# Kernel optimization log

Measured on AMD Instinct MI355X. Metric: run time of the kernel, lower is better.

The kernel has to match this reference:

```python
"""One inference step of a hybrid decoder trunk (DEPTH layers) for a prompt group and a sample group that share the same weights.

Each layer has two sub-layers, each with sandwich RMSNorm and adaLN (shift/scale/gate) from a per-sequence conditioning vector c:
  1) a parallel head-group token mixer. ONE combined input projection W_in: D -> [u_A | v_A | B | C | h] (5*1024 columns).
     Group A (8 heads x 128) is a chunked gMLP spatial-gating unit: u * (tril(W_s[head]) v_norm + b[head]) over chunks of 128 positions.
     Group B (8 channel groups x 128) is a short gated convolution: B * causal_dwconv3(C * h).
     Each group's output is RMSNormed with its own gain, the two are concatenated and passed through ONE output projection W_out.
  2) a gated ConvFFN: up-projection -> causal depthwise conv (width 3) -> silu(gate) * value -> down-projection.

Inputs:
  x_prompt (BATCH, SEQ, D_MODEL), x_sample (DEC_BATCH, DEC_SEQ, D_MODEL)
  state_conv_mix (DEC_BATCH, DEPTH, 2, W_B)        last 2 rows of the conv input C*h per layer
  state_conv_ffn (DEC_BATCH, DEPTH, 2, 2*D_FF)     last 2 up-projected rows per layer
  c_prompt (BATCH, D_MODEL), c_sample (DEC_BATCH, D_MODEL), then weights stacked over DEPTH.
Returns the tuple
  (y_prompt (BATCH, SEQ, D_MODEL),
   y_sample (DEC_BATCH, DEC_SEQ, D_MODEL),
   new_conv_mix_prompt (BATCH, DEPTH, 2, W_B),
   new_conv_mix_sample (DEC_BATCH, DEPTH, 2, W_B),
   new_conv_ffn_prompt (BATCH, DEPTH, 2, 2*D_FF),
   new_conv_ffn_sample (DEC_BATCH, DEPTH, 2, 2*D_FF),
   chunk_v_prompt (BATCH, DEPTH, rows of last open chunk, W_A),
   chunk_v_sample (DEC_BATCH, DEPTH, rows of last open chunk, W_A)).
The chunk mixer takes no state input: the sample tokens start a new 128-aligned chunk at position PAST_LEN.
"""
import jax, jax.numpy as jnp
from jax import lax

D_MODEL = 2048
BATCH = 4
SEQ = 2048
DEPTH = 4
DEC_BATCH = 128
DEC_SEQ = 8

CHUNK = 128
N_HEADS_A = 8
HEAD_DIM_A = 128
W_A = N_HEADS_A * HEAD_DIM_A
W_B = D_MODEL - W_A
CONV_W = 3
D_FF = 5632
N_MOD = 6
IN_COLS = 2 * W_A + 3 * W_B
EPS = 1e-6


def rmsnorm(x, g):
    xf = x.astype(jnp.float32)
    y = xf * lax.rsqrt(jnp.mean(xf * xf, axis=-1, keepdims=True) + EPS)
    return (y * g.astype(jnp.float32)).astype(x.dtype)


def causal_conv3(x, past, w, b=None):
    """Depthwise causal conv of width 3 over positions.
    x: (B, T, C), past: (B, 2, C) previous inputs, w: (3, C).
    y[t] = w0*x[t-2] + w1*x[t-1] + w2*x[t] (+ b). Returns y and the last 2 input rows."""
    xp = jnp.concatenate([past.astype(x.dtype), x], axis=1)
    y = w[0] * xp[:, :-2] + w[1] * xp[:, 1:-1] + w[2] * xp[:, 2:]
    if b is not None:
        y = y + b
    return y, xp[:, -(CONV_W - 1):]


def chunk_spatial_gate(z, g_v, w_s, b_s):
    """gMLP spatial gating per head over 128-position chunks aligned with the segment start.
    z: (B, T, 2*W_A) = gelu(channel projection); w_s: (N_HEADS_A, CHUNK, CHUNK); b_s: (N_HEADS_A, CHUNK).
    out[t] = u[t] * (sum_{s<=t in chunk} W_s[t,s] v_norm[s] + b[t]).
    Returns out (B, T, W_A) and v_norm rows of the last (open) chunk."""
    bsz, t_len, _ = z.shape
    u, v = z[..., :W_A], z[..., W_A:]
    v = rmsnorm(v, g_v)
    blk = CHUNK if t_len >= CHUNK else t_len
    n_c = -(-t_len // blk)
    t_pad = n_c * blk
    vp = jnp.pad(v, ((0, 0), (0, t_pad - t_len), (0, 0)))
    vp = vp.reshape(bsz, n_c, blk, N_HEADS_A, HEAD_DIM_A)
    mask = jnp.tril(jnp.ones((blk, blk), dtype=bool))
    w = jnp.where(mask[None], w_s[:, :blk, :blk], jnp.zeros((), w_s.dtype))
    mixed = jnp.einsum('hts,bnshd->bnthd', w, vp)
    mixed = mixed + jnp.transpose(b_s[:, :blk])[None, None, :, :, None]
    mixed = mixed.reshape(bsz, t_pad, W_A)[:, :t_len]
    start = ((t_len - 1) // CHUNK) * CHUNK
    return u * mixed, v[:, start:]


def layer(x, c, past_mix, past_ffn, w_ada, b_ada, g_pre_mix, g_post_mix, g_pre_ffn, g_post_ffn,
          w_in, g_v, w_spatial, b_spatial, w_conv_mix, g_out_a, g_out_b, w_out,
          w_up, w_conv_ffn, b_conv_ffn, w_down):
    mod = jax.nn.silu(c) @ w_ada + b_ada
    sh1, sc1, gt1, sh2, sc2, gt2 = jnp.split(mod[:, None, :], N_MOD, axis=-1)

    h = rmsnorm(x, g_pre_mix) * (1 + sc1) + sh1
    proj = h @ w_in
    z_a = proj[..., :2 * W_A]
    gate_b = proj[..., 2 * W_A:2 * W_A + W_B]
    gate_c = proj[..., 2 * W_A + W_B:2 * W_A + 2 * W_B]
    h_b = proj[..., 2 * W_A + 2 * W_B:]
    out_a, v_rows = chunk_spatial_gate(jax.nn.gelu(z_a), g_v, w_spatial, b_spatial)
    conv_out, new_mix = causal_conv3(gate_c * h_b, past_mix, w_conv_mix)
    out_b = gate_b * conv_out
    merged = jnp.concatenate([rmsnorm(out_a, g_out_a), rmsnorm(out_b, g_out_b)], axis=-1) @ w_out
    x = x + gt1 * rmsnorm(merged, g_post_mix)

    h = rmsnorm(x, g_pre_ffn) * (1 + sc2) + sh2
    up = h @ w_up
    up_c, new_ffn = causal_conv3(up, past_ffn, w_conv_ffn, b_conv_ffn)
    ff = (jax.nn.silu(up_c[..., :D_FF]) * up_c[..., D_FF:]) @ w_down
    x = x + gt2 * rmsnorm(ff, g_post_ffn)
    return x, new_mix, new_ffn, v_rows


def run_trunk(x, c, past_mix, past_ffn, w_ada, b_ada, g_pre_mix, g_post_mix, g_pre_ffn, g_post_ffn,
              w_in, g_v, w_spatial, b_spatial, w_conv_mix, g_out_a, g_out_b, w_out,
              w_up, w_conv_ffn, b_conv_ffn, w_down):
    """past_mix: (B, DEPTH, 2, W_B), past_ffn: (B, DEPTH, 2, 2*D_FF)."""
    mixes, ffns, vrows = [], [], []
    for l in range(DEPTH):
        x, nm, nf, vr = layer(x, c, past_mix[:, l], past_ffn[:, l], w_ada[l], b_ada[l],
                              g_pre_mix[l], g_post_mix[l], g_pre_ffn[l], g_post_ffn[l],
                              w_in[l], g_v[l], w_spatial[l], b_spatial[l], w_conv_mix[l],
                              g_out_a[l], g_out_b[l], w_out[l],
                              w_up[l], w_conv_ffn[l], b_conv_ffn[l], w_down[l])
        mixes.append(nm)
        ffns.append(nf)
        vrows.append(vr)
    return x, jnp.stack(mixes, axis=1), jnp.stack(ffns, axis=1), jnp.stack(vrows, axis=1)


def setup_inputs(seed: int = 0) -> dict:
    key = jax.random.key(seed)
    ks = jax.random.split(key, 26)
    f32 = jnp.float32
    nrm = lambda k, shape, s: jax.random.normal(k, shape, f32) * s
    gain = lambda k, shape: 1.0 + 0.05 * jax.random.normal(k, shape, f32)
    return {
        "x_prompt": nrm(ks[0], (BATCH, SEQ, D_MODEL), 1.0),
        "x_sample": nrm(ks[1], (DEC_BATCH, DEC_SEQ, D_MODEL), 1.0),
        "state_conv_mix": nrm(ks[2], (DEC_BATCH, DEPTH, CONV_W - 1, W_B), 1.0),
        "state_conv_ffn": nrm(ks[3], (DEC_BATCH, DEPTH, CONV_W - 1, 2 * D_FF), 1.0),
        "c_prompt": nrm(ks[4], (BATCH, D_MODEL), 1.0),
        "c_sample": nrm(ks[5], (DEC_BATCH, D_MODEL), 1.0),
        "w_ada": nrm(ks[6], (DEPTH, D_MODEL, N_MOD * D_MODEL), 0.5 * D_MODEL ** -0.5),
        "b_ada": nrm(ks[7], (DEPTH, N_MOD * D_MODEL), 0.02),
        "g_pre_mix": gain(ks[8], (DEPTH, D_MODEL)),
        "g_post_mix": gain(ks[9], (DEPTH, D_MODEL)),
        "g_pre_ffn": gain(ks[10], (DEPTH, D_MODEL)),
        "g_post_ffn": gain(ks[11], (DEPTH, D_MODEL)),
        "w_in": nrm(ks[12], (DEPTH, D_MODEL, IN_COLS), D_MODEL ** -0.5),
        "g_v": gain(ks[13], (DEPTH, W_A)),
        "w_spatial": nrm(ks[14], (DEPTH, N_HEADS_A, CHUNK, CHUNK), 0.5 * CHUNK ** -0.5),
        "b_spatial": 1.0 + nrm(ks[15], (DEPTH, N_HEADS_A, CHUNK), 0.02),
        "w_conv_mix": nrm(ks[16], (DEPTH, CONV_W, W_B), CONV_W ** -0.5),
        "g_out_a": gain(ks[17], (DEPTH, W_A)),
        "g_out_b": gain(ks[18], (DEPTH, W_B)),
        "w_out": nrm(ks[19], (DEPTH, W_A + W_B, D_MODEL), (W_A + W_B) ** -0.5),
        "w_up": nrm(ks[20], (DEPTH, D_MODEL, 2 * D_FF), D_MODEL ** -0.5),
        "w_conv_ffn": nrm(ks[21], (DEPTH, CONV_W, 2 * D_FF), CONV_W ** -0.5),
        "b_conv_ffn": nrm(ks[22], (DEPTH, 2 * D_FF), 0.02),
        "w_down": nrm(ks[23], (DEPTH, D_FF, D_MODEL), D_FF ** -0.5),
    }


def reference(x_prompt, x_sample, state_conv_mix, state_conv_ffn, c_prompt, c_sample,
              w_ada, b_ada, g_pre_mix, g_post_mix, g_pre_ffn, g_post_ffn,
              w_in, g_v, w_spatial, b_spatial, w_conv_mix, g_out_a, g_out_b, w_out,
              w_up, w_conv_ffn, b_conv_ffn, w_down):
    weights = (w_ada, b_ada, g_pre_mix, g_post_mix, g_pre_ffn, g_post_ffn,
               w_in, g_v, w_spatial, b_spatial, w_conv_mix, g_out_a, g_out_b, w_out,
               w_up, w_conv_ffn, b_conv_ffn, w_down)
    bp = x_prompt.shape[0]
    zero_mix = jnp.zeros((bp, DEPTH, CONV_W - 1, W_B), x_prompt.dtype)
    zero_ffn = jnp.zeros((bp, DEPTH, CONV_W - 1, 2 * D_FF), x_prompt.dtype)
    y_prompt, mix_p, ffn_p, vrows_p = run_trunk(x_prompt, c_prompt, zero_mix, zero_ffn, *weights)
    y_sample, mix_s, ffn_s, vrows_s = run_trunk(x_sample, c_sample, state_conv_mix, state_conv_ffn, *weights)
    return (y_prompt, y_sample, mix_p, mix_s, ffn_p, ffn_s, vrows_p, vrows_s)
```

## Files before the change

### kernel.hip

```cpp
#include <hip/hip_runtime.h>
#include <cstdio>
#include <cstdint>
#ifndef MK_PER_PHASE
#define MK_PER_PHASE 0
#endif
#ifndef REP_GEMM
#define REP_GEMM 1
#endif
#ifndef REP_PRO
#define REP_PRO 1
#endif
#ifndef REP_MIX
#define REP_MIX 1
#endif
#ifndef REP_CONV
#define REP_CONV 1
#endif
#define GG0(...) for (int _r = 0; _r < REP_GEMM; ++_r) { __VA_ARGS__ }
#define GG1(...) for (int _r = 0; _r < REP_GEMM; ++_r) { __VA_ARGS__ }
#define GG2(...) for (int _r = 0; _r < REP_GEMM; ++_r) { __VA_ARGS__ }
#define GG3(...) for (int _r = 0; _r < REP_GEMM; ++_r) { __VA_ARGS__ }
#define GG4(...) for (int _r = 0; _r < REP_GEMM; ++_r) { __VA_ARGS__ }
#define T0(...) for (int _r = 0; _r < REP_PRO; ++_r) { __VA_ARGS__; }
#define T1(...) __VA_ARGS__
#define T2(...) for (int _r = 0; _r < REP_MIX; ++_r) { __VA_ARGS__; }
#define T3(...) __VA_ARGS__
#define T4(...) for (int _r = 0; _r < REP_CONV; ++_r) { __VA_ARGS__; }
#define T5(...) __VA_ARGS__
#define MA(...) __VA_ARGS__
#define MB(...) __VA_ARGS__
namespace pg8 {
#define PG8_LAS __attribute__((address_space(3)))
typedef unsigned short bf16_t;
typedef short bf16x8 __attribute__((ext_vector_type(8)));
typedef float f32x4 __attribute__((ext_vector_type(4)));
typedef unsigned u32x4 __attribute__((ext_vector_type(4)));
constexpr int BM = 256, BK = 64, HALF = 128, HTB = HALF * BK * 2  , STAGE_BYTES = 8 * HTB, NXCD = 8, WGM = 8;

__host__ __device__ __forceinline__ int lds_byte(int r, int c) { const int st = (r >> 4) * 2 + (c >> 5), rr = r & 15, cc = c & 31, ob = rr * 64 + cc * 2; return st * 1024 + (ob ^ (((ob >> 9) & 1) << 5)); }
__host__ __device__ __forceinline__ void stage_rc(int b, int& R, int& C) { const int st = b / 1024, sb = b % 1024, swz = sb ^ (((sb >> 9) & 1) << 5); R = (st >> 1) * 16 + swz / 64; C = (st & 1) * 32 + (swz % 64) / 2; }
__host__ __device__ __forceinline__ int perm32(int rho) { const int n = rho >> 4, i = rho & 15; return 8 * (i >> 2) + 4 * n + (i & 3); }

struct Unit { int pm, pn, ks; };
struct Gemm { const bf16_t* A; const bf16_t* Bt; int M, N, K; };

struct StaticOrder {
    int nM, nN, nwg, G, c, KT;
    __host__ __device__ void init(int M, int N, int K, int G_, int c_) { nM = M / BM; nN = N / BM; nwg = nM * nN; G = G_; c = c_; KT = K / BK; }
    __host__ __device__ bool next(int i, Unit& u) const {
        const long L = (long)i * G + c; if (L >= nwg) return false;
        int wgid = (int)L; { const int q = nwg / NXCD, r = nwg % NXCD, xcd = wgid % NXCD, off = wgid / NXCD; wgid = (xcd < r ? xcd * (q + 1) : r * (q + 1) + (xcd - r) * q) + off; }
        const int nig = WGM * nN, gid = wgid / nig, fm = gid * WGM, gsz = (nM - fm) < WGM ? (nM - fm) : WGM;
        u.pm = fm + ((wgid % nig) % gsz); u.pn = (wgid % nig) / gsz; u.ks = -1; return true;
    }
    __device__ __forceinline__ int k0(const Unit&) const { return 0; }
    __device__ __forceinline__ int nt(const Unit&) const { return KT; }
    __device__ __forceinline__ void a_ready(const Unit&) const {}
    __device__ __forceinline__ void done(const Unit&) const {}
};
struct SplitOrder {
    int G, c, KB;
    __host__ __device__ void init(int K, int G_, int c_) { G = G_; c = c_; KB = K / 128; }
    __host__ __device__ bool next(int i, Unit& u) const {
        const int L = i * G + c; if (L >= 512) return false;
        if (L < 256) { const int x = L & 7, j = L >> 3; u.pm = 4 * x + (j >> 3); u.pn = j & 7; u.ks = -1; }
        else { const int Ls = L - 256, j = Ls >> 3; u.pm = 32 + (j >> 3); u.pn = j & 7; u.ks = Ls & 7; }
        return true;
    }
    __device__ __forceinline__ int k0(const Unit& u) const { const int base = KB >> 3, rem = KB & 7; return u.ks < 0 ? 0 : 128 * (u.ks * base + (u.ks < rem ? u.ks : rem)); }
    __device__ __forceinline__ int nt(const Unit& u) const { const int base = KB >> 3, rem = KB & 7; return u.ks < 0 ? 2 * KB : 2 * (base + (u.ks < rem ? 1 : 0)); }
    __device__ __forceinline__ void a_ready(const Unit&) const {}
    __device__ __forceinline__ void done(const Unit&) const {}
};

__device__ __forceinline__ unsigned cvt_pk_bf16(float lo, float hi) { unsigned r; asm volatile("v_cvt_pk_bf16_f32 %0, %1, %2" : "=v"(r) : "v"(lo), "v"(hi)); return r; }
typedef float f32x2 __attribute__((ext_vector_type(2)));
__device__ __forceinline__ float gelu_tanh(float x) {
    const float z = x * (1.5957691216f + 0.0713548163f * x * x);
    const float e = __builtin_amdgcn_exp2f(-1.4426950409f * z);
    return x * __builtin_amdgcn_rcpf(1.0f + e);
}
struct EpiBf16G {
    static constexpr bool PERM = true, AFTER_DRAIN = false;
    bf16_t* O; int ldc; int ngelu;
    __device__ __forceinline__ void operator()(const f32x4 (&acc)[2][2][4][2], const Unit& u, int wr, int wc, int fr, int fq) const {
        const int row0 = u.pm * BM + wr * 64 + fr; const int col0 = u.pn * BM + wc * 32 + 8 * fq;
        const bool act = u.pn < ngelu;
#pragma unroll
        for (int ai = 0; ai < 2; ++ai)
#pragma unroll
            for (int m = 0; m < 4; ++m) { bf16_t* rowp = O + (size_t)(row0 + ai * HALF + m * 16) * ldc + col0;
#pragma unroll
                for (int bj = 0; bj < 2; ++bj) { f32x4 v0 = acc[ai][bj][m][0], v1 = acc[ai][bj][m][1];
                    if (act) {
#pragma unroll
                        for (int j = 0; j < 4; ++j) { v0[j] = gelu_tanh(v0[j]); v1[j] = gelu_tanh(v1[j]); } }
                    u32x4 w; w.x = cvt_pk_bf16(v0[0], v0[1]); w.y = cvt_pk_bf16(v0[2], v0[3]); w.z = cvt_pk_bf16(v1[0], v1[1]); w.w = cvt_pk_bf16(v1[2], v1[3]);
                    *(u32x4*)(rowp + bj * HALF) = w; } }
    }
};
struct EpiF32 {
    static constexpr bool PERM = false, AFTER_DRAIN = false;
    float* C; int ldc; const float* bias; float* Cpart;
    __device__ __forceinline__ void operator()(const f32x4 (&acc)[2][2][4][2], const Unit& u, int wr, int wc, int fr, int fq) const {
        const int row0 = u.pm * BM + wr * 64 + fr, col0 = u.pn * BM + wc * 32 + 4 * fq;
        float* Cb = u.ks < 0 ? C : Cpart + (ptrdiff_t)(u.ks * 1024 - 32 * BM) * ldc;
        f32x4 bv[2][2];
#pragma unroll
        for (int bj = 0; bj < 2; ++bj)
#pragma unroll
            for (int n = 0; n < 2; ++n) bv[bj][n] = bias ? *(const f32x4*)(bias + col0 + bj * HALF + n * 16) : (f32x4){0.f, 0.f, 0.f, 0.f};
#pragma unroll
        for (int ai = 0; ai < 2; ++ai)
#pragma unroll
            for (int m = 0; m < 4; ++m) { float* rowp = Cb + (size_t)(row0 + ai * HALF + m * 16) * ldc + col0;
#pragma unroll
                for (int bj = 0; bj < 2; ++bj)
#pragma unroll
                    for (int n = 0; n < 2; ++n) *(f32x4*)(rowp + bj * HALF + n * 16) = acc[ai][bj][m][n] + bv[bj][n]; }
    }
};
template <class Epi, class Sched, bool ALIGN_EPI = false, bool SP2 = false>
__device__ __forceinline__ void gemm_phase(PG8_LAS unsigned char* lds, const Gemm g, const Sched& S, const Epi& E) {
    int tid_ = threadIdx.x; asm volatile("" : "+v"(tid_));
    const int tid = tid_, wid = __builtin_amdgcn_readfirstlane(tid >> 6), lane = tid & 63, wr = wid >> 2, wc = wid & 3, fr = lane & 15, fq = lane >> 4;
    const int K = g.K;
    unsigned voffA[2], voffB[2];
#pragma unroll
    for (int i = 0; i < 2; ++i) { int R, C; stage_rc(tid * 16 + i * 8192, R, C); const int Rb = Epi::PERM ? ((R & ~31) + perm32(R & 31)) : R;
        voffA[i] = (unsigned)(R * K + C) * 2u; voffB[i] = (unsigned)(Rb * K + C) * 2u; }
    const size_t kstep = (size_t)(BK * 2);
    const size_t hstep = (size_t)HALF * K * 2;
    const size_t tstep = 2 * hstep;
    const unsigned ldsw = (unsigned)wid * 1024u;
    const int aoff = lds_byte(wr * 64 + fr, fq * 8), boff = lds_byte(wc * 32 + fr, fq * 8);
#define PG8_SA(b, h) (((b) * 2 + (h)) * HTB)
#define PG8_SB(b, h) ((4 + (b) * 2 + (h)) * HTB)
#define PG8_STAGE(bufoff, gbase, voff) do { _Pragma("unroll") for (int _i = 0; _i < 2; ++_i) \
        __builtin_amdgcn_global_load_lds((const unsigned*)((const char*)(gbase) + (voff)[_i]), (PG8_LAS unsigned*)(lds + (bufoff) + ldsw + _i * 8192), 16, 0, 0); } while (0)
#define PG8_LDA(dst, b, h) do { _Pragma("unroll") for (int m = 0; m < 4; ++m) _Pragma("unroll") for (int k = 0; k < 2; ++k) dst[m][k] = *(const PG8_LAS bf16x8*)(lds + PG8_SA(b, h) + aoff + m * 2048 + k * 1024); } while (0)
#define PG8_LDB(dst, b, h) do { _Pragma("unroll") for (int n = 0; n < 2; ++n) _Pragma("unroll") for (int k = 0; k < 2; ++k) dst[n][k] = *(const PG8_LAS bf16x8*)(lds + PG8_SB(b, h) + boff + n * 2048 + k * 1024); } while (0)
#define PG8_MMA(ai, bj, At, Bt) do { __builtin_amdgcn_s_setprio(1); _Pragma("unroll") for (int m = 0; m < 4; ++m) _Pragma("unroll") for (int n = 0; n < 2; ++n) _Pragma("unroll") for (int k = 0; k < 2; ++k) \
        acc[ai][bj][m][n] = __builtin_amdgcn_mfma_f32_16x16x32_bf16(Bt[n][k], At[m][k], acc[ai][bj][m][n], 0, 0, 0); __builtin_amdgcn_s_setprio(0); } while (0)
#define PG8_WAIT_V(n) asm volatile("s_waitcnt vmcnt(" #n ")" ::: "memory")
#define PG8_WAIT_L(n) asm volatile("s_waitcnt lgkmcnt(" #n ")" ::: "memory")
#define PG8_BAR __builtin_amdgcn_s_barrier()
#define PG8_SCHED __builtin_amdgcn_sched_barrier(0)
    Unit cur, nxt; int ui = 0;
    if (!S.next(0, cur)) return;
    f32x4 acc[2][2][4][2];
#pragma unroll
    for (int a = 0; a < 2; ++a)
#pragma unroll
        for (int b = 0; b < 2; ++b)
#pragma unroll
            for (int m = 0; m < 4; ++m)
#pragma unroll
                for (int n = 0; n < 2; ++n) acc[a][b][m][n] = (f32x4){0.f, 0.f, 0.f, 0.f};
    bf16x8 At[4][2], B0[2][2], B1[2][2];
    const char* cA = (const char*)g.A + (size_t)cur.pm * tstep + (size_t)S.k0(cur) * 2; const char* cB = (const char*)g.Bt + (size_t)cur.pn * tstep + (size_t)S.k0(cur) * 2;
    S.a_ready(cur);
    if constexpr (SP2) {
        PG8_STAGE(PG8_SB(0, 0), cB, voffB); PG8_STAGE(PG8_SB(0, 1), cB + hstep, voffB); PG8_STAGE(PG8_SA(0, 0), cA, voffA); PG8_STAGE(PG8_SA(0, 1), cA + hstep, voffA);
        if (wr == 1) PG8_BAR;
        PG8_WAIT_V(2); PG8_BAR;
        PG8_STAGE(PG8_SB(1, 0), cB + kstep, voffB); PG8_STAGE(PG8_SA(1, 0), cA + kstep, voffA); PG8_STAGE(PG8_SB(1, 1), cB + hstep + kstep, voffB);
        PG8_WAIT_V(6); PG8_BAR;
    } else {
        PG8_STAGE(PG8_SB(0, 0), cB, voffB); PG8_STAGE(PG8_SA(0, 0), cA, voffA); PG8_STAGE(PG8_SB(0, 1), cB + hstep, voffB); PG8_STAGE(PG8_SA(0, 1), cA + hstep, voffA);
        if (wr == 1) PG8_BAR;
        PG8_WAIT_V(4); PG8_BAR;
        PG8_STAGE(PG8_SB(1, 0), cB + kstep, voffB); PG8_STAGE(PG8_SA(1, 0), cA + kstep, voffA); PG8_STAGE(PG8_SB(1, 1), cB + hstep + kstep, voffB);
// ... 32 lines not shown
            PG8_LDB(B1, 1, 1); PG8_STAGE(PG8_SB(1, 0), b3, voffB);
            PG8_BAR; PG8_WAIT_L(0); PG8_MMA(0, 1, At, B1); PG8_BAR;
            PG8_LDA(At, 1, 1); PG8_STAGE(PG8_SA(1, 0), a3, voffA);
            PG8_BAR; PG8_WAIT_L(0); PG8_MMA(1, 0, At, B0); PG8_BAR; PG8_SCHED;
            PG8_STAGE(PG8_SB(1, 1), b3 + hstep, voffB);
            PG8_WAIT_V(6); PG8_BAR; PG8_MMA(1, 1, At, B1); PG8_BAR;
            }
        }
        if constexpr (ALIGN_EPI) { if (wr == 0) PG8_BAR; }
        if constexpr (!Epi::AFTER_DRAIN) { E(acc, cur, wr, wc, fr, fq); S.done(cur); }
        if (!has_next) break;
#pragma unroll
        for (int a = 0; a < 2; ++a)
#pragma unroll
            for (int b = 0; b < 2; ++b)
#pragma unroll
                for (int m = 0; m < 4; ++m)
#pragma unroll
                    for (int n = 0; n < 2; ++n) acc[a][b][m][n] = (f32x4){0.f, 0.f, 0.f, 0.f};
        cur = nxt; cA = nA; cB = nB; ++ui;
        if constexpr (ALIGN_EPI) { if (wr == 1) PG8_BAR; }
    }
    PG8_WAIT_V(0);
    if constexpr (!ALIGN_EPI) { if (wr == 0) PG8_BAR; }
    PG8_BAR;
    if constexpr (Epi::AFTER_DRAIN) { E.fused(acc, cur, wr, wc, fr, fq, lds, wid, lane); S.done(cur); }
#undef PG8_SA
#undef PG8_SB
#undef PG8_STAGE
#undef PG8_LDA
#undef PG8_LDB
#undef PG8_MMA
#undef PG8_WAIT_V
#undef PG8_WAIT_L
#undef PG8_BAR
#undef PG8_SCHED
}
}

constexpr int DM = 2048, NP = 4, TP = 2048, NL = 4, NS = 128, TS = 8;
constexpr int MP = NP * TP, MS = NS * TS, M = MP + MS;
constexpr int WA = 1024, WB = 1024, INC = 5120, FF = 5632, FF2 = 2 * FF, NMOD = 6 * DM, NMODALL = NL * NMOD;
constexpr int NSEQ = NP + NS;
constexpr float EPS = 1e-6f;
constexpr size_t O_YP = 0, O_YS = O_YP + (size_t)MP * DM, O_MIXP = O_YS + (size_t)MS * DM, O_MIXS = O_MIXP + (size_t)NP * NL * 2 * WB,
                 O_FFNP = O_MIXS + (size_t)NS * NL * 2 * WB, O_FFNS = O_FFNP + (size_t)NP * NL * 2 * FF2, O_CVP = O_FFNS + (size_t)NS * NL * 2 * FF2,
                 O_CVS = O_CVP + (size_t)NP * NL * 128 * WA, O_END = O_CVS + (size_t)NS * NL * TS * WA;
static_assert(O_END == 38141952, "output size");
constexpr size_t MiB = 1u << 20;
constexpr size_t WS_CTL = 0, CTL_ZERO_BYTES = 1 * MiB;
constexpr size_t WS_SC = 1 * MiB;
constexpr size_t WS_MOD = 2 * MiB;
constexpr size_t WS_WIN = 50 * MiB, WS_WOUT = 130 * MiB, WS_WUP = 162 * MiB, WS_WDN = 338 * MiB, WS_WADA = 426 * MiB;
constexpr size_t WS_X = 618 * MiB, WS_H = 690 * MiB, WS_PROJ = 726 * MiB, WS_MRG = 816 * MiB, WS_Y = 852 * MiB, WS_UP = 924 * MiB, WS_ACT = 1122 * MiB, WS_PART = 1221 * MiB, WS_END = 1285 * MiB;
static_assert(WS_MOD + (size_t)256 * NMODALL * 4 <= WS_WIN && WS_WIN + (size_t)NL * INC * DM * 2 <= WS_WOUT && WS_WOUT + (size_t)NL * DM * DM * 2 <= WS_WUP &&
              WS_WUP + (size_t)NL * FF2 * DM * 2 <= WS_WDN && WS_WDN + (size_t)NL * DM * FF * 2 <= WS_WADA && WS_WADA + (size_t)NMODALL * DM * 2 <= WS_X &&
              WS_X + (size_t)M * DM * 4 <= WS_H && WS_H + (size_t)M * DM * 2 <= WS_PROJ && WS_PROJ + (size_t)M * INC * 2 <= WS_MRG && WS_MRG + (size_t)M * DM * 2 <= WS_Y &&
              WS_Y + (size_t)M * DM * 4 <= WS_UP && WS_UP + (size_t)M * FF2 * 2 <= WS_ACT && WS_ACT + (size_t)M * FF * 2 <= WS_PART && WS_PART + (size_t)8 * MS * DM * 4 <= WS_END, "d_ws map");
constexpr int CW_BAR = 4096;
constexpr int RING_BYTES = 131072;
constexpr int MISC_OFF = RING_BYTES;
constexpr int TAB_OFF = RING_BYTES + 1024;
constexpr int LDS_BYTES = 147456;
constexpr int NWAVES = 8, NTHREADS = 512;
constexpr int NPHASES = 3 + 8 * NL;

#define GAS __attribute__((address_space(1)))
#define LAS __attribute__((address_space(3)))
typedef unsigned short bf16;
typedef unsigned v4u __attribute__((ext_vector_type(4)));
typedef unsigned v2u __attribute__((ext_vector_type(2)));
typedef float f32x4 __attribute__((ext_vector_type(4)));
typedef short bf16x8 __attribute__((ext_vector_type(8)));
typedef short s16x4 __attribute__((ext_vector_type(4)));
typedef GAS unsigned gu32;
#define RLX_AGENT __ATOMIC_RELAXED, __HIP_MEMORY_SCOPE_AGENT
#define LDS_WAIT() asm volatile("s_waitcnt lgkmcnt(0)" ::: "memory")
#define VM_WAIT() asm volatile("s_waitcnt vmcnt(0)" ::: "memory")
__device__ __forceinline__ unsigned pk2(float lo, float hi) { return pg8::cvt_pk_bf16(lo, hi); }
__device__ __forceinline__ float bflo(unsigned w) { return __builtin_bit_cast(float, w << 16); }
__device__ __forceinline__ float bfhi(unsigned w) { return __builtin_bit_cast(float, w & 0xffff0000u); }
__device__ __forceinline__ void unpack8(const v4u w, float (&f)[8]) { f[0] = bflo(w.x); f[1] = bfhi(w.x); f[2] = bflo(w.y); f[3] = bfhi(w.y); f[4] = bflo(w.z); f[5] = bfhi(w.z); f[6] = bflo(w.w); f[7] = bfhi(w.w); }
__device__ __forceinline__ v4u pack8(const float (&f)[8]) { v4u w; w.x = pk2(f[0], f[1]); w.y = pk2(f[2], f[3]); w.z = pk2(f[4], f[5]); w.w = pk2(f[6], f[7]); return w; }
__device__ __forceinline__ float wave_sum(float v) {
#pragma unroll
    for (int o = 1; o < 64; o <<= 1) v += __shfl_xor(v, o);
    return v;
}
__device__ __forceinline__ float silu_f(float x) { return x * __builtin_amdgcn_rcpf(1.0f + __builtin_amdgcn_exp2f(-1.4426950409f * x)); }

#define XB_TMO      128
#define XB_XCNT(j)  (256  + 64 * (j))
#define XB_XSUB(j)  (1280 + 64 * (j))
#define XB_XGEN(j)  (2304 + 64 * (j))
#define XB_TOP      3328
#define XB_TOPGEN   3392
#define XCD_BAR_WORDS 3456
#define XB_SPIN_CAP (1u << 18)

__device__ __forceinline__ unsigned xb_ld(unsigned* p)              { return __hip_atomic_load(p, __ATOMIC_RELAXED, __HIP_MEMORY_SCOPE_AGENT); }
__device__ __forceinline__ unsigned xb_add(unsigned* p, unsigned v) { return __hip_atomic_fetch_add(p, v, __ATOMIC_RELAXED, __HIP_MEMORY_SCOPE_AGENT); }
__device__ __forceinline__ unsigned xb_xcc_id() { return (unsigned)__builtin_amdgcn_s_getreg((3 << 11) | 20) & 0xFu; }
#define XB_SPIN(cond, bar) do { unsigned _sp = 0; while (cond) { __builtin_amdgcn_s_sleep(1); \
    if ((++_sp & 255u) == 0u) { if (xb_ld(&(bar)[XB_TMO])) break; if (_sp > XB_SPIN_CAP) { atomicAdd(&(bar)[XB_TMO], 1u); break; } } } } while (0)

struct XcdBarrier {
    unsigned* bar; unsigned x;
    volatile LAS unsigned* st;
};

__device__ __forceinline__ XcdBarrier xcd_barrier_post(unsigned* bar, volatile LAS unsigned* st) {
// ... 79 lines not shown
    }
    LDS_WAIT(); asm volatile("" ::: "memory");
}
__device__ __forceinline__ void p0a_prologue(Ctx& F) {
    unsigned char* const ws = kws();
    const int lane = opqv(F.lane);
    const int gw = F.bid * NWAVES + F.wave, NGW = F.G * NWAVES;
    LAS float* T = (LAS float*)(F.lds + F.wave * 16384);
    constexpr int I_IN = (DM / 64) * (INC / 64), I_OUT = (DM / 64) * (DM / 64), I_UP = (DM / 64) * (FF2 / 64), I_DN = (FF / 64) * (DM / 64), I_ADA = (DM / 64) * (NMOD / 64);
    constexpr int I_LAYER = I_IN + I_OUT + I_UP + I_DN + I_ADA;
    for (int it = gw; it < NL * I_LAYER; it += NGW) {
        const int l = it / I_LAYER; int r = it - l * I_LAYER;
        const float* W; bf16* WT; int K, N;
        if (r < I_IN)                      { W = karg(12) + (size_t)l * DM * INC;  WT = ((bf16*)(ws + WS_WIN))  + (size_t)l * INC * DM;  K = DM; N = INC; }
        else if ((r -= I_IN) < I_OUT)      { W = karg(19) + (size_t)l * DM * DM;   WT = ((bf16*)(ws + WS_WOUT)) + (size_t)l * DM * DM;   K = DM; N = DM; }
        else if ((r -= I_OUT) < I_UP)      { W = karg(20) + (size_t)l * DM * FF2;  WT = ((bf16*)(ws + WS_WUP))  + (size_t)l * FF2 * DM;  K = DM; N = FF2; }
        else if ((r -= I_UP) < I_DN)       { W = karg(23) + (size_t)l * FF * DM;   WT = ((bf16*)(ws + WS_WDN))  + (size_t)l * DM * FF;   K = FF; N = DM; }
        else { r -= I_DN;                    W = karg(6)  + (size_t)l * DM * NMOD; WT = ((bf16*)(ws + WS_WADA)) + (size_t)l * NMOD * DM; K = DM; N = NMOD; }
        p0_transpose_item(W, K, N, WT, T, r, lane);
    }
    for (int r = gw; r < 256; r += NGW) {
        v2u* o = (v2u*)(((bf16*)(ws + WS_SC)) + (size_t)r * DM) + lane;
        if (r < NSEQ) { const f32x4* c = (const f32x4*)(r < NP ? karg(4) + (size_t)r * DM : karg(5) + (size_t)(r - NP) * DM) + lane;
#pragma unroll
            for (int j = 0; j < 8; ++j) { const f32x4 v = c[64 * j]; v2u w; w.x = pk2(silu_f(v.x), silu_f(v.y)); w.y = pk2(silu_f(v.z), silu_f(v.w)); o[64 * j] = w; } }
        else {
#pragma unroll
            for (int j = 0; j < 8; ++j) o[64 * j] = (v2u){0u, 0u}; }
    }
}
__device__ __forceinline__ const float* x_in_row(const Ctx& F, int m) { return m < MP ? karg(0) + (size_t)m * DM : karg(1) + (size_t)(m - MP) * DM; }
__device__ __forceinline__ void norm_mod_store(const f32x4 (&x)[8], const float* g, const float* sc, const float* sh, bf16* hrow, int lane) {
    float ss = 0.f;
#pragma unroll
    for (int j = 0; j < 8; ++j) ss += (x[j].x * x[j].x + x[j].y * x[j].y) + (x[j].z * x[j].z + x[j].w * x[j].w);
    const float rs = __builtin_amdgcn_rsqf(wave_sum(ss) * (1.0f / DM) + EPS);
    v2u* o = (v2u*)hrow + lane;
#pragma unroll
    for (int j = 0; j < 8; ++j) { const f32x4 gv = ((const f32x4*)g)[lane + 64 * j], sv = ((const f32x4*)sc)[lane + 64 * j], hv = ((const f32x4*)sh)[lane + 64 * j];
        const f32x4 h = x[j] * rs * gv * (sv + 1.0f) + hv; v2u w; w.x = pk2(h.x, h.y); w.y = pk2(h.z, h.w); o[64 * j] = w; }
}
__device__ __forceinline__ void p0c_h0(Ctx& F) {
    unsigned char* const ws = kws();
    const int lane = opqv(F.lane);
    const int gw = F.bid * NWAVES + F.wave, NGW = F.G * NWAVES;
    for (int m = gw; m < M; m += NGW) {
        const float* mod = ((float*)(ws + WS_MOD)) + (size_t)seq_of(m) * NMODALL;
        const f32x4* xr = (const f32x4*)x_in_row(F, m) + lane; f32x4 x[8];
#pragma unroll
        for (int j = 0; j < 8; ++j) x[j] = xr[64 * j];
        norm_mod_store(x, karg(8), mod + DM, mod, ((bf16*)(ws + WS_H)) + (size_t)m * DM, lane);
    }
}
template <bool MID> __device__ __forceinline__ void row_update(Ctx& F, int l) {
    unsigned char* const ws = kws();
    float* const out = kout();
    const int lane = opqv(F.lane);
    const int gw = F.bid * NWAVES + F.wave, NGW = F.G * NWAVES;
    const bool fin = !MID && (l == NL - 1);
    const float* gpost = (MID ? karg(9) : karg(11)) + (size_t)l * DM;
    const float* gpre = MID ? karg(10) + (size_t)l * DM : karg(8) + (size_t)(l + 1 < NL ? l + 1 : l) * DM;
    for (int m = gw; m < M; m += NGW) {
        const float* mod = ((float*)(ws + WS_MOD)) + (size_t)seq_of(m) * NMODALL + (size_t)l * NMOD;
        const float* gt = mod + (MID ? 2 : 5) * DM;
        const float* sc = MID ? mod + 4 * DM : mod + NMOD + DM;
        const float* sh = MID ? mod + 3 * DM : mod + NMOD;
        const f32x4* yr = (const f32x4*)(((float*)(ws + WS_Y)) + (size_t)m * DM) + lane;
        const f32x4* xr = (const f32x4*)((MID && l == 0) ? x_in_row(F, m) : ((float*)(ws + WS_X)) + (size_t)m * DM) + lane;
        f32x4 y[8], x[8]; float ss = 0.f;
#pragma unroll
        for (int j = 0; j < 8; ++j) { y[j] = yr[64 * j]; x[j] = xr[64 * j]; }
        if (m >= MP) {
            const f32x4* pr = (const f32x4*)(((float*)(ws + WS_PART)) + (size_t)(m - MP) * DM) + lane;
#pragma unroll
            for (int j = 0; j < 8; ++j) y[j] = pr[64 * j];
#pragma unroll 1
            for (int ks = 1; ks < 8; ++ks) {
#pragma unroll
                for (int j = 0; j < 8; ++j) y[j] = y[j] + pr[(size_t)ks * (MS * DM / 4) + 64 * j]; }
        }
#pragma unroll
        for (int j = 0; j < 8; ++j) ss += (y[j].x * y[j].x + y[j].y * y[j].y) + (y[j].z * y[j].z + y[j].w * y[j].w);
        const float rs = __builtin_amdgcn_rsqf(wave_sum(ss) * (1.0f / DM) + EPS);
#pragma unroll
        for (int j = 0; j < 8; ++j) { const f32x4 gp = ((const f32x4*)gpost)[lane + 64 * j], gv = ((const f32x4*)gt)[lane + 64 * j]; x[j] = x[j] + gv * (y[j] * rs * gp); }
        if (fin) { f32x4* o = (f32x4*)(out + (size_t)m * DM) + lane;
#pragma unroll
            for (int j = 0; j < 8; ++j) o[64 * j] = x[j]; }
        else { f32x4* o = (f32x4*)(((float*)(ws + WS_X)) + (size_t)m * DM) + lane;
#pragma unroll
            for (int j = 0; j < 8; ++j) o[64 * j] = x[j];
            norm_mod_store(x, gpre, sc, sh, ((bf16*)(ws + WS_H)) + (size_t)m * DM, lane); }
    }
}
__device__ __forceinline__ s16x4 lds_tr16(LAS unsigned char* p) { return __builtin_bit_cast(s16x4, __builtin_amdgcn_ds_read_tr16_b64_v4i16((LAS s16x4*)p)); }
__device__ __forceinline__ void mixer_a_unit(Ctx& F, int l, int u) {
    unsigned char* const ws = kws();
    float* const out = kout();
    const int lane = opqv(F.lane), h = F.wave;
    const bool samp = u >= 64;
    const int bsel = u >> 4, ci = u & 15;
    const int m0 = samp ? MP + (u - 64) * 128 : bsel * TP + ci * 128;
    const bf16* P = ((bf16*)(ws + WS_PROJ)) + (size_t)m0 * INC;
    LAS float* R = (LAS float*)(F.lds + TAB_OFF);
    LAS float* SSQ = R + 128;
    __syncthreads();
    {
        const float* gv = karg(13) + (size_t)l * WA;
        const bool wr_rows = samp || ci == 15;
        for (int i = 0; i < 16; ++i) {
            const int s = 16 * h + i;
            const bf16* vr = P + (size_t)s * INC + WA;
            const v4u a = *(const v4u*)(vr + 8 * lane), b = *(const v4u*)(vr + 512 + 8 * lane);
            float fa[8], fb[8]; unpack8(a, fa); unpack8(b, fb);
            float ss = 0.f;
#pragma unroll
            for (int j = 0; j < 8; ++j) ss += fa[j] * fa[j] + fb[j] * fb[j];
            const float r = __builtin_amdgcn_rsqf(wave_sum(ss) * (1.0f / WA) + EPS);
            if (lane == 0) R[s] = r;
            if (wr_rows) {
                float* o = samp ? out + O_CVS + ((size_t)(((u - 64) * 16 + (s >> 3)) * NL + l) * TS + (s & 7)) * WA
                                : out + O_CVP + ((size_t)(bsel * NL + l) * 128 + s) * WA;
                const f32x4 g0 = *(const f32x4*)(gv + 8 * lane), g1 = *(const f32x4*)(gv + 8 * lane + 4), g2 = *(const f32x4*)(gv + 512 + 8 * lane), g3 = *(const f32x4*)(gv + 512 + 8 * lane + 4);
                *(f32x4*)(o + 8 * lane) = (f32x4){fa[0], fa[1], fa[2], fa[3]} * r * g0; *(f32x4*)(o + 8 * lane + 4) = (f32x4){fa[4], fa[5], fa[6], fa[7]} * r * g1;
                *(f32x4*)(o + 512 + 8 * lane) = (f32x4){fb[0], fb[1], fb[2], fb[3]} * r * g2; *(f32x4*)(o + 512 + 8 * lane + 4) = (f32x4){fb[4], fb[5], fb[6], fb[7]} * r * g3;
            }
        }
    }
    __syncthreads();
    LAS unsigned char* vt = F.lds + h * 16384;
    const float* Wsp = karg(14) + ((size_t)l * 8 + h) * 128 * 128;
    const float* bsp = karg(15) + (size_t)(l * 8 + h) * 128;
    const float* gvh = karg(13) + (size_t)l * WA + 128 * h;
    const float* gah = karg(17) + (size_t)l * WA + 128 * h;
    const int g = lane >> 4, i16 = lane & 15, q = i16 >> 2, p = i16 & 3;
#pragma unroll 1
    for (int dh = 0; dh < 2; ++dh) {
#pragma unroll
        for (int it = 0; it < 16; ++it) { const int s = it * 8 + (lane >> 3);
            const v4u x = *(const v4u*)(P + (size_t)s * INC + WA + 128 * h + 64 * dh + 8 * (lane & 7));
            *(LAS v4u*)(vt + s * 128 + (lane & 7) * 16) = x; }
        LDS_WAIT(); asm volatile("" ::: "memory");
        bf16x8 vf[4][4];
#pragma unroll
        for (int ks = 0; ks < 4; ++ks)
// ... 131 lines not shown
    const int b = samp ? seg - 512 : seg >> 7, t0 = samp ? 0 : (seg & 127) * 16, nrows = samp ? 8 : 16;
    const int m0 = samp ? MP + b * 8 : seg * 16;
    const int jg = cc * 512 + 8 * lane, jv = FF + jg;
    const float* wc = karg(21) + (size_t)l * 3 * FF2; const float* bc = karg(22) + (size_t)l * FF2;
    float w0g[8], w1g[8], w2g[8], bg[8], w0v[8], w1v[8], w2v[8], bv[8], g2[8], g1[8], v2[8], v1[8];
#define LD8F(dst, ptr) do { const f32x4 _a = *(const f32x4*)(ptr), _b = *(const f32x4*)((ptr) + 4); dst[0] = _a.x; dst[1] = _a.y; dst[2] = _a.z; dst[3] = _a.w; dst[4] = _b.x; dst[5] = _b.y; dst[6] = _b.z; dst[7] = _b.w; } while (0)
    LD8F(w0g, wc + jg); LD8F(w1g, wc + FF2 + jg); LD8F(w2g, wc + 2 * FF2 + jg); LD8F(bg, bc + jg);
    LD8F(w0v, wc + jv); LD8F(w1v, wc + FF2 + jv); LD8F(w2v, wc + 2 * FF2 + jv); LD8F(bv, bc + jv);
    if (samp) { const float* st = karg(3) + (size_t)(b * NL + l) * 2 * FF2; LD8F(g2, st + jg); LD8F(v2, st + jv); LD8F(g1, st + FF2 + jg); LD8F(v1, st + FF2 + jv); }
    else if (t0 == 0) {
#pragma unroll
        for (int j = 0; j < 8; ++j) { g2[j] = 0.f; g1[j] = 0.f; v2[j] = 0.f; v1[j] = 0.f; } }
    else { unpack8(*(const v4u*)(((bf16*)(ws + WS_UP)) + (size_t)(m0 - 2) * FF2 + jg), g2); unpack8(*(const v4u*)(((bf16*)(ws + WS_UP)) + (size_t)(m0 - 2) * FF2 + jv), v2);
           unpack8(*(const v4u*)(((bf16*)(ws + WS_UP)) + (size_t)(m0 - 1) * FF2 + jg), g1); unpack8(*(const v4u*)(((bf16*)(ws + WS_UP)) + (size_t)(m0 - 1) * FF2 + jv), v1); }
    const bool tail = samp || (t0 + 16 == TP);
    float* offn = (samp ? out + O_FFNS : out + O_FFNP) + (size_t)(b * NL + l) * 2 * FF2;
#pragma unroll 8
    for (int r = 0; r < nrows; ++r) {
        float xg[8], xv[8], a[8];
        unpack8(*(const v4u*)(((bf16*)(ws + WS_UP)) + (size_t)(m0 + r) * FF2 + jg), xg); unpack8(*(const v4u*)(((bf16*)(ws + WS_UP)) + (size_t)(m0 + r) * FF2 + jv), xv);
#pragma unroll
        for (int j = 0; j < 8; ++j) { const float G = w0g[j] * g2[j] + w1g[j] * g1[j] + w2g[j] * xg[j] + bg[j], V = w0v[j] * v2[j] + w1v[j] * v1[j] + w2v[j] * xv[j] + bv[j]; a[j] = silu_f(G) * V; }
        *(v4u*)(((bf16*)(ws + WS_ACT)) + (size_t)(m0 + r) * FF + jg) = pack8(a);
        if (tail && r >= nrows - 2) { float* o = offn + (size_t)(r - (nrows - 2)) * FF2;
            *(f32x4*)(o + jg) = (f32x4){xg[0], xg[1], xg[2], xg[3]}; *(f32x4*)(o + jg + 4) = (f32x4){xg[4], xg[5], xg[6], xg[7]};
            *(f32x4*)(o + jv) = (f32x4){xv[0], xv[1], xv[2], xv[3]}; *(f32x4*)(o + jv + 4) = (f32x4){xv[4], xv[5], xv[6], xv[7]}; }
#pragma unroll
        for (int j = 0; j < 8; ++j) { g2[j] = g1[j]; g1[j] = xg[j]; v2[j] = v1[j]; v1[j] = xv[j]; }
    }
#undef LD8F
}
__device__ __forceinline__ void p6_conv_ffn(Ctx& F, int l) {
    const int gw = F.bid * NWAVES + F.wave, NGW = F.G * NWAVES;
    constexpr int NITEMS = (512 + NS) * 11;
    for (int it = gw; it < NITEMS; it += NGW) conv_ffn_item(F, l, it);
}

__device__ __forceinline__ int opq(int v) { asm volatile("" : "+s"(v)); return v; }
struct Args { const float* in[24]; float* out; unsigned char* ws; int ph_lo, ph_hi; };
__global__ void __launch_bounds__(NTHREADS, 2) fwd(Args args) {
    extern __shared__ __attribute__((aligned(16))) unsigned char lds_raw[];
    Ctx F;
    F.lds = (LAS unsigned char*)lds_raw;
    volatile LAS unsigned* MISC = (volatile LAS unsigned*)(F.lds + MISC_OFF);
    F.tid = threadIdx.x; F.lane = F.tid & 63; F.wave = __builtin_amdgcn_readfirstlane(F.tid >> 6);
    F.G = gridDim.x; F.bid = blockIdx.x;
    gu32* ctl = (gu32*)(args.ws + WS_CTL);
    for (int u = F.tid; u < (LDS_BYTES - MISC_OFF) / 4; u += NTHREADS) ((LAS unsigned*)(F.lds + MISC_OFF))[u] = 0u;
    __syncthreads();
#if MK_PER_PHASE
#define SEAM(k) do { } while (0)
#else
    XcdBarrier bar = xcd_barrier_post((unsigned*)(ctl + CW_BAR), MISC + 8);
#define SEAM(k) do { if (lo <= (k) && (k) + 1 < hi) xcd_barrier(bar); } while (0)
#endif
    const int lo = args.ph_lo, hi = args.ph_hi;
#define IN(k) (lo <= (k) && (k) < hi)
    if (IN(0)) { T0(p0a_prologue(F)); }
    SEAM(0);
    if (IN(1)) {
        pg8::Gemm g{((bf16*)(kws() + WS_SC)), ((bf16*)(kws() + WS_WADA)), 256, NMODALL, DM}; pg8::StaticOrder S; S.init(256, NMODALL, DM, F.G, opq(F.bid));
        pg8::EpiF32 E{((float*)(kws() + WS_MOD)), NMODALL, karg(7), nullptr};
        GG0(pg8::gemm_phase<pg8::EpiF32, pg8::StaticOrder, true, true>(F.lds, g, S, E);)
    }
    SEAM(1);
    if (IN(2)) { T1(p0c_h0(F)); }
    SEAM(2);
#pragma unroll 1
    for (int l = 0; l < NL; ++l) {
        const int pb = 3 + 8 * l;
        if (IN(pb + 0)) {
            pg8::Gemm g{((bf16*)(kws() + WS_H)), ((bf16*)(kws() + WS_WIN)) + (size_t)l * INC * DM, M, INC, DM}; pg8::StaticOrder S; S.init(M, INC, DM, F.G, opq(F.bid));
            pg8::EpiBf16G E{((bf16*)(kws() + WS_PROJ)), INC, 8};
            GG1(pg8::gemm_phase<pg8::EpiBf16G, pg8::StaticOrder, true, true>(F.lds, g, S, E);)
        }
        SEAM(pb + 0);
        if (IN(pb + 1)) { T2(p2_mixer(F, l)); }
        SEAM(pb + 1);
        if (IN(pb + 2)) {
            pg8::Gemm g{((bf16*)(kws() + WS_MRG)), ((bf16*)(kws() + WS_WOUT)) + (size_t)l * DM * DM, M, DM, DM}; pg8::SplitOrder S; S.init(DM, F.G, opq(F.bid));
            pg8::EpiF32 E{((float*)(kws() + WS_Y)), DM, nullptr, ((float*)(kws() + WS_PART))};
            GG2(pg8::gemm_phase<pg8::EpiF32, pg8::SplitOrder, true, true>(F.lds, g, S, E);)
        }
        SEAM(pb + 2);
        if (IN(pb + 3)) { T3(row_update<true>(F, l)); }
        SEAM(pb + 3);
        if (IN(pb + 4)) {
            pg8::Gemm g{((bf16*)(kws() + WS_H)), ((bf16*)(kws() + WS_WUP)) + (size_t)l * FF2 * DM, M, FF2, DM}; pg8::StaticOrder S; S.init(M, FF2, DM, F.G, opq(F.bid));
            pg8::EpiBf16G E{((bf16*)(kws() + WS_UP)), FF2, 0};
            GG3(pg8::gemm_phase<pg8::EpiBf16G, pg8::StaticOrder, true, true>(F.lds, g, S, E);)
        }
        SEAM(pb + 4);
        if (IN(pb + 5)) { T4(p6_conv_ffn(F, l)); }
        SEAM(pb + 5);
        if (IN(pb + 6)) {
            pg8::Gemm g{((bf16*)(kws() + WS_ACT)), ((bf16*)(kws() + WS_WDN)) + (size_t)l * DM * FF, M, DM, FF}; pg8::SplitOrder S; S.init(FF, F.G, opq(F.bid));
            pg8::EpiF32 E{((float*)(kws() + WS_Y)), DM, nullptr, ((float*)(kws() + WS_PART))};
            GG4(pg8::gemm_phase<pg8::EpiF32, pg8::SplitOrder, true, true>(F.lds, g, S, E);)
        }
        SEAM(pb + 6);
        if (IN(pb + 7)) { T5(row_update<false>(F, l)); }
        SEAM(pb + 7);
    }
#undef IN
#undef SEAM
}

extern "C" void kernel_launch(void* const* d_in, const int* in_sizes, int n_in, void* d_out, int out_size, void* d_ws, size_t ws_size, hipStream_t stream) {
    static int grid = 0;
    if (grid == 0) {
        if (n_in != 24 || in_sizes[0] != MP * DM || (size_t)out_size != O_END || ws_size < WS_END) {
            fprintf(stderr, "kernel_launch: unexpected shapes (n_in %d, in0 %d, out %d, ws %zu); nothing launched\n", n_in, n_in > 0 ? in_sizes[0] : -1, out_size, ws_size); grid = -1; return; }
        int dev = 0, cus = 0, per_cu = 0;
        if (hipGetDevice(&dev) != hipSuccess || hipDeviceGetAttribute(&cus, hipDeviceAttributeMultiprocessorCount, dev) != hipSuccess) { grid = -1; return; }
        if (hipFuncSetAttribute((const void*)fwd, hipFuncAttributeMaxDynamicSharedMemorySize, LDS_BYTES) != hipSuccess) { fprintf(stderr, "kernel_launch: hipFuncSetAttribute failed\n"); grid = -1; return; }
        if (hipOccupancyMaxActiveBlocksPerMultiprocessor(&per_cu, (const void*)fwd, NTHREADS, LDS_BYTES) != hipSuccess || per_cu < 1) { fprintf(stderr, "kernel_launch: occupancy query says %d blocks per CU\n", per_cu); }
        (void)hipGetLastError();
        grid = cus;
    }
    if (grid < 0) return;
    if (hipMemsetAsync((char*)d_ws + WS_CTL, 0, CTL_ZERO_BYTES, stream) != hipSuccess) return;
    Args a{};
    for (int i = 0; i < 24; ++i) a.in[i] = (const float*)d_in[i];
    a.out = (float*)d_out; a.ws = (unsigned char*)d_ws;
#if MK_PER_PHASE
    for (int p = 0; p < NPHASES; ++p) { a.ph_lo = p; a.ph_hi = p + 1; hipLaunchKernelGGL(fwd, dim3(grid), dim3(NTHREADS), LDS_BYTES, stream, a); }
#else
    a.ph_lo = 0; a.ph_hi = NPHASES;
    hipLaunchKernelGGL(fwd, dim3(grid), dim3(NTHREADS), LDS_BYTES, stream, a);
#endif
    const hipError_t le = hipPeekAtLastError();
    if (le != hipSuccess) fprintf(stderr, "kernel_launch: launch failed: %s\n", hipGetErrorName(le));
}
```

Baseline: 5.100 ms.

## Store W_out/W_down GEMM outputs as bf16 and rebalance row-update work

```diff
diff --git a/kernel.hip b/kernel.hip
--- a/kernel.hip
+++ b/kernel.hip
@@ -15,6 +15,12 @@
 #endif
 #ifndef REP_CONV
 #define REP_CONV 1
+#endif
+#ifndef REP_ROW
+#define REP_ROW 1
+#endif
+#ifndef REP_BAR
+#define REP_BAR 1
 #endif
 #define GG0(...) for (int _r = 0; _r < REP_GEMM; ++_r) { __VA_ARGS__ }
 #define GG1(...) for (int _r = 0; _r < REP_GEMM; ++_r) { __VA_ARGS__ }
@@ -118,6 +124,31 @@
                 for (int bj = 0; bj < 2; ++bj)
 #pragma unroll
                     for (int n = 0; n < 2; ++n) *(f32x4*)(rowp + bj * HALF + n * 16) = acc[ai][bj][m][n] + bv[bj][n]; }
+    }
+};
+struct EpiY {
+    static constexpr bool PERM = true, AFTER_DRAIN = false;
+    bf16_t* Y; float* Cpart; int ldc;
+    __device__ __forceinline__ void operator()(const f32x4 (&acc)[2][2][4][2], const Unit& u, int wr, int wc, int fr, int fq) const {
+        const int row0 = u.pm * BM + wr * 64 + fr; const int col0 = u.pn * BM + wc * 32 + 8 * fq;
+        if (u.ks < 0) {
+#pragma unroll
+            for (int ai = 0; ai < 2; ++ai)
+#pragma unroll
+                for (int m = 0; m < 4; ++m) { bf16_t* rowp = Y + (size_t)(row0 + ai * HALF + m * 16) * ldc + col0;
+#pragma unroll
+                    for (int bj = 0; bj < 2; ++bj) { const f32x4 v0 = acc[ai][bj][m][0], v1 = acc[ai][bj][m][1];
+                        u32x4 w; w.x = cvt_pk_bf16(v0[0], v0[1]); w.y = cvt_pk_bf16(v0[2], v0[3]); w.z = cvt_pk_bf16(v1[0], v1[1]); w.w = cvt_pk_bf16(v1[2], v1[3]);
+                        *(u32x4*)(rowp + bj * HALF) = w; } }
+        } else {
+            float* Cb = Cpart + (ptrdiff_t)(u.ks * 1024 - 32 * BM) * ldc;
+#pragma unroll
+            for (int ai = 0; ai < 2; ++ai)
+#pragma unroll
+                for (int m = 0; m < 4; ++m) { float* rowp = Cb + (size_t)(row0 + ai * HALF + m * 16) * ldc + col0;
+#pragma unroll
+                    for (int bj = 0; bj < 2; ++bj) { *(f32x4*)(rowp + bj * HALF) = acc[ai][bj][m][0]; *(f32x4*)(rowp + bj * HALF + 4) = acc[ai][bj][m][1]; } }
+        }
     }
 };
 template <class Epi, class Sched, bool ALIGN_EPI = false, bool SP2 = false>
@@ -256,11 +287,11 @@
 constexpr size_t WS_SC = 1 * MiB;
 constexpr size_t WS_MOD = 2 * MiB;
 constexpr size_t WS_WIN = 50 * MiB, WS_WOUT = 130 * MiB, WS_WUP = 162 * MiB, WS_WDN = 338 * MiB, WS_WADA = 426 * MiB;
-constexpr size_t WS_X = 618 * MiB, WS_H = 690 * MiB, WS_PROJ = 726 * MiB, WS_MRG = 816 * MiB, WS_Y = 852 * MiB, WS_UP = 924 * MiB, WS_ACT = 1122 * MiB, WS_PART = 1221 * MiB, WS_END = 1285 * MiB;
+constexpr size_t WS_X = 618 * MiB, WS_H = 690 * MiB, WS_PROJ = 726 * MiB, WS_MRG = 816 * MiB, WS_YB = 852 * MiB, WS_UP = 924 * MiB, WS_ACT = 1122 * MiB, WS_PART = 1221 * MiB, WS_END = 1285 * MiB;
 static_assert(WS_MOD + (size_t)256 * NMODALL * 4 <= WS_WIN && WS_WIN + (size_t)NL * INC * DM * 2 <= WS_WOUT && WS_WOUT + (size_t)NL * DM * DM * 2 <= WS_WUP &&
               WS_WUP + (size_t)NL * FF2 * DM * 2 <= WS_WDN && WS_WDN + (size_t)NL * DM * FF * 2 <= WS_WADA && WS_WADA + (size_t)NMODALL * DM * 2 <= WS_X &&
-              WS_X + (size_t)M * DM * 4 <= WS_H && WS_H + (size_t)M * DM * 2 <= WS_PROJ && WS_PROJ + (size_t)M * INC * 2 <= WS_MRG && WS_MRG + (size_t)M * DM * 2 <= WS_Y &&
-              WS_Y + (size_t)M * DM * 4 <= WS_UP && WS_UP + (size_t)M * FF2 * 2 <= WS_ACT && WS_ACT + (size_t)M * FF * 2 <= WS_PART && WS_PART + (size_t)8 * MS * DM * 4 <= WS_END, "d_ws map");
+              WS_X + (size_t)M * DM * 4 <= WS_H && WS_H + (size_t)M * DM * 2 <= WS_PROJ && WS_PROJ + (size_t)M * INC * 2 <= WS_MRG && WS_MRG + (size_t)M * DM * 2 <= WS_YB &&
+              WS_YB + (size_t)M * DM * 2 <= WS_UP && WS_UP + (size_t)M * FF2 * 2 <= WS_ACT && WS_ACT + (size_t)M * FF * 2 <= WS_PART && WS_PART + (size_t)8 * MS * DM * 4 <= WS_END, "d_ws map");
 constexpr int CW_BAR = 4096;
 constexpr int RING_BYTES = 131072;
 constexpr int MISC_OFF = RING_BYTES;
@@ -446,6 +477,25 @@
         norm_mod_store(x, karg(8), mod + DM, mod, ((bf16*)(ws + WS_H)) + (size_t)m * DM, lane);
     }
 }
+template <bool MID> __device__ __forceinline__ void row_finish(f32x4 (&x)[8], const f32x4 (&y)[8], int m, int l, bool fin, const float* gpost, const float* gpre, unsigned char* ws, float* out, int lane) {
+    const float* mod = ((float*)(ws + WS_MOD)) + (size_t)seq_of(m) * NMODALL + (size_t)l * NMOD;
+    const float* gt = mod + (MID ? 2 : 5) * DM;
+    const float* sc = MID ? mod + 4 * DM : mod + NMOD + DM;
+    const float* sh = MID ? mod + 3 * DM : mod + NMOD;
+    float ss = 0.f;
+#pragma unroll
+    for (int j = 0; j < 8; ++j) ss += (y[j].x * y[j].x + y[j].y * y[j].y) + (y[j].z * y[j].z + y[j].w * y[j].w);
+    const float rs = __builtin_amdgcn_rsqf(wave_sum(ss) * (1.0f / DM) + EPS);
+#pragma unroll
+    for (int j = 0; j < 8; ++j) { const f32x4 gp = ((const f32x4*)gpost)[lane + 64 * j], gv = ((const f32x4*)gt)[lane + 64 * j]; x[j] = x[j] + gv * (y[j] * rs * gp); }
+    if (fin) { f32x4* o = (f32x4*)(out + (size_t)m * DM) + lane;
+#pragma unroll
+        for (int j = 0; j < 8; ++j) o[64 * j] = x[j]; }
+    else { f32x4* o = (f32x4*)(((float*)(ws + WS_X)) + (size_t)m * DM) + lane;
+#pragma unroll
+        for (int j = 0; j < 8; ++j) o[64 * j] = x[j];
+        norm_mod_store(x, gpre, sc, sh, ((bf16*)(ws + WS_H)) + (size_t)m * DM, lane); }
+}
 template <bool MID> __device__ __forceinline__ void row_update(Ctx& F, int l) {
     unsigned char* const ws = kws();
     float* const out = kout();
@@ -454,37 +504,33 @@
     const bool fin = !MID && (l == NL - 1);
     const float* gpost = (MID ? karg(9) : karg(11)) + (size_t)l * DM;
     const float* gpre = MID ? karg(10) + (size_t)l * DM : karg(8) + (size_t)(l + 1 < NL ? l + 1 : l) * DM;
-    for (int m = gw; m < M; m += NGW) {
-        const float* mod = ((float*)(ws + WS_MOD)) + (size_t)seq_of(m) * NMODALL + (size_t)l * NMOD;
-        const float* gt = mod + (MID ? 2 : 5) * DM;
-        const float* sc = MID ? mod + 4 * DM : mod + NMOD + DM;
-        const float* sh = MID ? mod + 3 * DM : mod + NMOD;
-        const f32x4* yr = (const f32x4*)(((float*)(ws + WS_Y)) + (size_t)m * DM) + lane;
+    for (int ms = NGW - 1 - gw; ms < MS; ms += NGW) {
+        const int m = MP + ms;
         const f32x4* xr = (const f32x4*)((MID && l == 0) ? x_in_row(F, m) : ((float*)(ws + WS_X)) + (size_t)m * DM) + lane;
-        f32x4 y[8], x[8]; float ss = 0.f;
-#pragma unroll
-        for (int j = 0; j < 8; ++j) { y[j] = yr[64 * j]; x[j] = xr[64 * j]; }
-        if (m >= MP) {
-            const f32x4* pr = (const f32x4*)(((float*)(ws + WS_PART)) + (size_t)(m - MP) * DM) + lane;
-#pragma unroll
-            for (int j = 0; j < 8; ++j) y[j] = pr[64 * j];
-#pragma unroll 1
-            for (int ks = 1; ks < 8; ++ks) {
-#pragma unroll
-                for (int j = 0; j < 8; ++j) y[j] = y[j] + pr[(size_t)ks * (MS * DM / 4) + 64 * j]; }
-        }
-#pragma unroll
-        for (int j = 0; j < 8; ++j) ss += (y[j].x * y[j].x + y[j].y * y[j].y) + (y[j].z * y[j].z + y[j].w * y[j].w);
-        const float rs = __builtin_amdgcn_rsqf(wave_sum(ss) * (1.0f / DM) + EPS);
-#pragma unroll
-        for (int j = 0; j < 8; ++j) { const f32x4 gp = ((const f32x4*)gpost)[lane + 64 * j], gv = ((const f32x4*)gt)[lane + 64 * j]; x[j] = x[j] + gv * (y[j] * rs * gp); }
-        if (fin) { f32x4* o = (f32x4*)(out + (size_t)m * DM) + lane;
-#pragma unroll
-            for (int j = 0; j < 8; ++j) o[64 * j] = x[j]; }
-        else { f32x4* o = (f32x4*)(((float*)(ws + WS_X)) + (size_t)m * DM) + lane;
-#pragma unroll
-            for (int j = 0; j < 8; ++j) o[64 * j] = x[j];
-            norm_mod_store(x, gpre, sc, sh, ((bf16*)(ws + WS_H)) + (size_t)m * DM, lane); }
+        const f32x4* pr = (const f32x4*)(((float*)(ws + WS_PART)) + (size_t)ms * DM) + lane;
+        f32x4 y[8], x[8];
+#pragma unroll
+        for (int j = 0; j < 8; ++j) { x[j] = xr[64 * j]; y[j] = pr[64 * j]; }
+#pragma unroll
+        for (int ks = 1; ks < 8; ++ks) {
+#pragma unroll
+            for (int j = 0; j < 8; ++j) y[j] = y[j] + pr[(size_t)ks * (MS * DM / 4) + 64 * j]; }
+        row_finish<MID>(x, y, m, l, fin, gpost, gpre, ws, out, lane);
+    }
+    for (int m0 = gw; m0 < MP; m0 += 2 * NGW) {
+        const int m1 = m0 + NGW; const bool two = m1 < MP;
+        const int m1c = two ? m1 : m0;
+        const f32x4* xr0 = (const f32x4*)((MID && l == 0) ? x_in_row(F, m0) : ((float*)(ws + WS_X)) + (size_t)m0 * DM) + lane;
+        const f32x4* xr1 = (const f32x4*)((MID && l == 0) ? x_in_row(F, m1c) : ((float*)(ws + WS_X)) + (size_t)m1c * DM) + lane;
+        const v2u* yr0 = (const v2u*)(((bf16*)(ws + WS_YB)) + (size_t)m0 * DM) + lane;
+        const v2u* yr1 = (const v2u*)(((bf16*)(ws + WS_YB)) + (size_t)m1c * DM) + lane;
+        f32x4 x0[8], x1[8], y0[8], y1[8]; v2u yb0[8], yb1[8];
+#pragma unroll
+        for (int j = 0; j < 8; ++j) { yb0[j] = yr0[64 * j]; yb1[j] = yr1[64 * j]; x0[j] = xr0[64 * j]; x1[j] = xr1[64 * j]; }
+#pragma unroll
+        for (int j = 0; j < 8; ++j) { y0[j] = (f32x4){bflo(yb0[j].x), bfhi(yb0[j].x), bflo(yb0[j].y), bfhi(yb0[j].y)}; y1[j] = (f32x4){bflo(yb1[j].x), bfhi(yb1[j].x), bflo(yb1[j].y), bfhi(yb1[j].y)}; }
+        row_finish<MID>(x0, y0, m0, l, fin, gpost, gpre, ws, out, lane);
+        if (two) row_finish<MID>(x1, y1, m1, l, fin, gpost, gpre, ws, out, lane);
     }
 }
 __device__ __forceinline__ s16x4 lds_tr16(LAS unsigned char* p) { return __builtin_bit_cast(s16x4, __builtin_amdgcn_ds_read_tr16_b64_v4i16((LAS s16x4*)p)); }
@@ -722,7 +768,7 @@
 #define SEAM(k) do { } while (0)
 #else
     XcdBarrier bar = xcd_barrier_post((unsigned*)(ctl + CW_BAR), MISC + 8);
-#define SEAM(k) do { if (lo <= (k) && (k) + 1 < hi) xcd_barrier(bar); } while (0)
+#define SEAM(k) do { if (lo <= (k) && (k) + 1 < hi) { for (int _r = 0; _r < REP_BAR; ++_r) xcd_barrier(bar); } } while (0)
 #endif
     const int lo = args.ph_lo, hi = args.ph_hi;
 #define IN(k) (lo <= (k) && (k) < hi)
@@ -749,8 +795,8 @@
         SEAM(pb + 1);
         if (IN(pb + 2)) {
             pg8::Gemm g{((bf16*)(kws() + WS_MRG)), ((bf16*)(kws() + WS_WOUT)) + (size_t)l * DM * DM, M, DM, DM}; pg8::SplitOrder S; S.init(DM, F.G, opq(F.bid));
-            pg8::EpiF32 E{((float*)(kws() + WS_Y)), DM, nullptr, ((float*)(kws() + WS_PART))};
-            GG2(pg8::gemm_phase<pg8::EpiF32, pg8::SplitOrder, true, true>(F.lds, g, S, E);)
+            pg8::EpiY E{((bf16*)(kws() + WS_YB)), ((float*)(kws() + WS_PART)), DM};
+            GG2(pg8::gemm_phase<pg8::EpiY, pg8::SplitOrder, true, true>(F.lds, g, S, E);)
         }
         SEAM(pb + 2);
         if (IN(pb + 3)) { T3(row_update<true>(F, l)); }
@@ -765,8 +811,8 @@
         SEAM(pb + 5);
         if (IN(pb + 6)) {
             pg8::Gemm g{((bf16*)(kws() + WS_ACT)), ((bf16*)(kws() + WS_WDN)) + (size_t)l * DM * FF, M, DM, FF}; pg8::SplitOrder S; S.init(FF, F.G, opq(F.bid));
-            pg8::EpiF32 E{((float*)(kws() + WS_Y)), DM, nullptr, ((float*)(kws() + WS_PART))};
-            GG4(pg8::gemm_phase<pg8::EpiF32, pg8::SplitOrder, true, true>(F.lds, g, S, E);)
+            pg8::EpiY E{((bf16*)(kws() + WS_YB)), ((float*)(kws() + WS_PART)), DM};
+            GG4(pg8::gemm_phase<pg8::EpiY, pg8::SplitOrder, true, true>(F.lds, g, S, E);)
         }
         SEAM(pb + 6);
         if (IN(pb + 7)) { T5(row_update<false>(F, l)); }
```

Measured after the change: 4.858 ms. 4.8% less time.
